# Kernel tuning notes

Measured on AMD Instinct MI355X. Metric: run time of the kernel, lower is better.

Reference implementation:

```python
"""Hybrid parallel-branch decoder trunk (Griffin-style gated merge of four causal token mixers).

Inputs:
  x          (BATCH, SEQ, D_MODEL) float32 residual stream
  norm_g     (DEPTH, D_MODEL)               pre-mixer RMSNorm gains
  w_in       (DEPTH, D_MODEL, IN_COLS)      single combined input projection (all branches + merge gates)
  pool_w     (DEPTH, N_GROUPS, GROUP_W, GROUP_W)  per-group linear map of the pooling mixer
  pool_scale (DEPTH, BRANCH_W)              per-channel scale of the pooling mixer
  conv_w     (DEPTH, CONV_K, BRANCH_W)      depthwise conv (width 31) of the Conformer module
  conv_b     (DEPTH, BRANCH_W)
  conv_ln_g, conv_ln_b (DEPTH, BRANCH_W)    channel LayerNorm after the depthwise conv
  sgu_ln_g, sgu_ln_b   (DEPTH, BRANCH_W)    LayerNorm on the gMLP v half
  sgu_w      (DEPTH, N_GROUPS, CHUNK, CHUNK) per-group causal position-mixing matrices
  sgu_b      (DEPTH, N_GROUPS, CHUNK)       per-position bias of the spatial gating unit
  sc_w       (DEPTH, SHORT_K, BRANCH_W)     depthwise width-3 short conv
  w_branch   (DEPTH, N_BRANCH, BRANCH_W, D_MODEL) per-branch projection to D_MODEL
  w_o        (DEPTH, D_MODEL, D_MODEL)      single output projection after the gated merge
  final_g    (D_MODEL,)                     final RMSNorm gain
Output: (BATCH, SEQ, D_MODEL)
"""
import jax, jax.numpy as jnp
from jax import lax

D_MODEL = 1024
BATCH = 32
SEQ = 2048
DEPTH = 2

N_BRANCH = 4
BRANCH_W = D_MODEL // 2
N_GROUPS = 4
GROUP_W = BRANCH_W // N_GROUPS
POOL_WINDOWS = (2, 4, 8, 16)
CONV_K = 31
SHORT_K = 3
CHUNK = 128
N_PIECES = 12
N_BRANCH_COLS = N_PIECES * BRANCH_W
IN_COLS = N_BRANCH_COLS + N_BRANCH * D_MODEL
RMS_EPS = 1e-6
LN_EPS = 1e-5


def rms_norm(x, g):
    xf = x.astype(jnp.float32)
    y = xf * lax.rsqrt(jnp.mean(xf * xf, axis=-1, keepdims=True) + RMS_EPS)
    return (y * g.astype(jnp.float32)).astype(x.dtype)


def layer_norm(x, g, b):
    xf = x.astype(jnp.float32)
    mu = jnp.mean(xf, axis=-1, keepdims=True)
    var = jnp.mean(jnp.square(xf - mu), axis=-1, keepdims=True)
    y = (xf - mu) * lax.rsqrt(var + LN_EPS)
    return (y * g.astype(jnp.float32) + b.astype(jnp.float32)).astype(x.dtype)


def causal_dwconv(x, w):
    k, c = w.shape
    return lax.conv_general_dilated(
        x, w[:, None, :].astype(x.dtype), window_strides=(1,), padding=[(k - 1, 0)],
        dimension_numbers=("NWC", "WIO", "NWC"), feature_group_count=c)


def pool_mixer(xa, pool_w, pool_scale):
    b, s, _ = xa.shape
    xf = xa.astype(jnp.float32)
    csum = jnp.cumsum(xf, axis=1)
    t = jnp.arange(1, s + 1, dtype=jnp.float32)
    groups = []
    for j, win in enumerate(POOL_WINDOWS):
        cj = csum[..., j * GROUP_W:(j + 1) * GROUP_W]
        prev = jnp.pad(cj, ((0, 0), (win, 0), (0, 0)))[:, :s]
        mean = (cj - prev) / jnp.minimum(t, float(win))[None, :, None]
        groups.append(mean - xf[..., j * GROUP_W:(j + 1) * GROUP_W])
    pooled = jnp.stack(groups, axis=2)
    mixed = jnp.einsum("bsgc,gcd->bsgd", pooled, pool_w.astype(jnp.float32))
    return (mixed.reshape(b, s, BRANCH_W) * pool_scale.astype(jnp.float32)).astype(xa.dtype)


def conformer_conv(a, gb, conv_w, conv_b, ln_g, ln_b):
    y = a * jax.nn.sigmoid(gb)
    y = causal_dwconv(y, conv_w) + conv_b.astype(y.dtype)
    return jax.nn.silu(layer_norm(y, ln_g, ln_b))


def spatial_gating(u, v, ln_g, ln_b, sgu_w, sgu_b):
    b, s, _ = u.shape
    v = layer_norm(v, ln_g, ln_b).reshape(b, s // CHUNK, CHUNK, N_GROUPS, GROUP_W)
    mask = jnp.tril(jnp.ones((CHUNK, CHUNK), dtype=v.dtype))
    ws = sgu_w.astype(v.dtype) * mask[None]
    sp = jnp.einsum("gts,bnsgc->bntgc", ws, v) + sgu_b.T.astype(v.dtype)[None, None, :, :, None]
    return u * sp.reshape(b, s, BRANCH_W)


def short_gated_conv(bg, cg, xs, sc_w):
    return bg * causal_dwconv(cg * xs, sc_w)


def setup_inputs(seed: int = 0) -> dict:
    key = jax.random.key(seed)
    ks = jax.random.split(key, 20)
    f32 = jnp.float32
    nrm = lambda k, shape, scale: jax.random.normal(k, shape, f32) * scale
    return {
        "x": jax.random.normal(ks[0], (BATCH, SEQ, D_MODEL), f32),
        "norm_g": 1.0 + nrm(ks[1], (DEPTH, D_MODEL), 0.02),
        "w_in": nrm(ks[2], (DEPTH, D_MODEL, IN_COLS), D_MODEL ** -0.5),
        "pool_w": nrm(ks[3], (DEPTH, N_GROUPS, GROUP_W, GROUP_W), GROUP_W ** -0.5),
        "pool_scale": 1.0 + nrm(ks[4], (DEPTH, BRANCH_W), 0.02),
        "conv_w": nrm(ks[5], (DEPTH, CONV_K, BRANCH_W), CONV_K ** -0.5),
        "conv_b": nrm(ks[6], (DEPTH, BRANCH_W), 0.01),
        "conv_ln_g": 1.0 + nrm(ks[7], (DEPTH, BRANCH_W), 0.02),
        "conv_ln_b": nrm(ks[8], (DEPTH, BRANCH_W), 0.01),
        "sgu_ln_g": 1.0 + nrm(ks[9], (DEPTH, BRANCH_W), 0.02),
        "sgu_ln_b": nrm(ks[10], (DEPTH, BRANCH_W), 0.01),
        "sgu_w": nrm(ks[11], (DEPTH, N_GROUPS, CHUNK, CHUNK), CHUNK ** -0.5),
        "sgu_b": 1.0 + nrm(ks[12], (DEPTH, N_GROUPS, CHUNK), 0.01),
        "sc_w": nrm(ks[13], (DEPTH, SHORT_K, BRANCH_W), SHORT_K ** -0.5),
        "w_branch": nrm(ks[14], (DEPTH, N_BRANCH, BRANCH_W, D_MODEL), BRANCH_W ** -0.5),
        "w_o": nrm(ks[15], (DEPTH, D_MODEL, D_MODEL), D_MODEL ** -0.5),
        "final_g": 1.0 + nrm(ks[16], (D_MODEL,), 0.02),
    }


def reference(x, norm_g, w_in, pool_w, pool_scale, conv_w, conv_b, conv_ln_g, conv_ln_b,
              sgu_ln_g, sgu_ln_b, sgu_w, sgu_b, sc_w, w_branch, w_o, final_g):
    b, s, d = x.shape
    for l in range(DEPTH):
        h = rms_norm(x, norm_g[l])
        proj = jnp.einsum("bsd,dk->bsk", h, w_in[l].astype(h.dtype))
        (p_x, p_gate, c_a, c_b, c_gate, g_u, g_v, g_gate,
         s_b, s_c, s_x, s_gate) = jnp.split(proj[..., :N_BRANCH_COLS], N_PIECES, axis=-1)
        merge_gates = jax.nn.sigmoid(proj[..., N_BRANCH_COLS:].reshape(b, s, N_BRANCH, d))

        z_pool = pool_mixer(p_x, pool_w[l], pool_scale[l]) * jax.nn.silu(p_gate)
        z_conv = conformer_conv(c_a, c_b, conv_w[l], conv_b[l], conv_ln_g[l], conv_ln_b[l]) * jax.nn.silu(c_gate)
        z_sgu = spatial_gating(g_u, g_v, sgu_ln_g[l], sgu_ln_b[l], sgu_w[l], sgu_b[l]) * jax.nn.silu(g_gate)
        z_sc = short_gated_conv(s_b, s_c, s_x, sc_w[l]) * jax.nn.silu(s_gate)

        z = jnp.stack([z_pool, z_conv, z_sgu, z_sc], axis=2)
        branch_out = jnp.einsum("bsnc,ncd->bsnd", z, w_branch[l].astype(z.dtype))
        merged = jnp.sum(merge_gates * branch_out, axis=2)
        x = x + jnp.einsum("bsd,de->bse", merged, w_o[l].astype(merged.dtype))
    return rms_norm(x, final_g)
```

## Files before the change

### kernel.hip

```cpp
#include <hip/hip_runtime.h>
#include <hip/hip_cooperative_groups.h>
#include <cstdio>
namespace cg = cooperative_groups;

#ifndef MULTI_LAUNCH
#define MULTI_LAUNCH 0
#endif

#ifndef REP_N
#define REP_N 1
#endif
#ifndef REP_A
#define REP_A 1
#endif
#ifndef REP_B
#define REP_B 1
#endif
#ifndef REP_C
#define REP_C 1
#endif
#define REP_M0 1
#define REP_M1 1
#define REP_M2 1
#define REP_M3 1
// ... 100 lines not shown
                        u32x4 w; w.x = cvt_pk_bf16(v0[0], v0[1]); w.y = cvt_pk_bf16(v0[2], v0[3]); w.z = cvt_pk_bf16(v1[0], v1[1]); w.w = cvt_pk_bf16(v1[2], v1[3]);
                        __builtin_nontemporal_store(w, (u32x4*)(rowp + bj * HALF)); } }
        } else {
            const int q = (u.pn - 8) >> 2, sub = (u.pn - 8) & 3; const int slot = (q == 0) ? 2 : (q == 1) ? 7 : (q == 2) ? 6 : 4;
            const int row0 = u.pm * BM + wr * 64 + fr, col0 = sub * HALF + wc * 32 + 8 * fq;
            bf16_t* Op = O + (size_t)slot * TS * BWID;
#pragma unroll
            for (int ai = 0; ai < 2; ++ai)
#pragma unroll
                for (int m = 0; m < 4; ++m) {
                    float f[8];
#pragma unroll
                    for (int n = 0; n < 2; ++n)
#pragma unroll
                        for (int j = 0; j < 4; ++j) { const float av = acc[ai][0][m][n][j], bv = acc[ai][1][m][n][j];
                            const float sg = __builtin_amdgcn_rcpf(1.0f + __builtin_amdgcn_exp2f(bv));
                            f[n * 4 + j] = av * ((q == 1) ? bv : (q == 0) ? sg : bv * sg); }
                    __builtin_nontemporal_store(pack8(f), (u32x4*)(Op + (size_t)(row0 + ai * HALF + m * 16) * BWID + col0)); }
        }
    }
};
struct EpiGateStore {
    static constexpr bool PERM = true;
    static __device__ __forceinline__ bool zero_after(const Unit&) { return true; }
    unsigned char* G;
    __device__ __forceinline__ void operator()(f32x4 (&acc)[2][2][4][2], const Unit& u, int wr, int wc, int fr_, int fq) const {
        int fr = fr_; asm volatile("" : "+v"(fr));
        unsigned char* gb = G + ((size_t)u.pm * 16 + u.pn) * 65536 + (((wr * 4 + wc) * 4 + fq) * 16 + fr) * 16;
        const float c255 = 1.0f / 255.0f;
#pragma unroll
        for (int ai = 0; ai < 2; ++ai)
#pragma unroll
            for (int m = 0; m < 4; ++m) {
                u32x4 w;
#pragma unroll
                for (int bj = 0; bj < 2; ++bj)
#pragma unroll
                    for (int n = 0; n < 2; ++n) { unsigned q = 0u;
#pragma unroll
                        for (int j = 0; j < 4; ++j) q = __builtin_amdgcn_cvt_pk_u8_f32(fmaxf(__builtin_amdgcn_rcpf(__builtin_fmaf(__builtin_amdgcn_exp2f(acc[ai][bj][m][n][j] * 0.03125f), c255, c255)), 1.0f), j, q);
                        w[bj * 2 + n] = q; }
                __builtin_nontemporal_store(w, (u32x4*)(gb + (ai * 4 + m) * 8192));
                __builtin_amdgcn_sched_barrier(0); }
    }
};
struct EpiGate {
    static constexpr bool PERM = true;
    static __device__ __forceinline__ bool zero_after(const Unit& u) { return u.br == 3; }
    const bf16_t* G; bf16_t* merged;
    __device__ __forceinline__ void operator()(f32x4 (&acc)[2][2][4][2], const Unit& u, int wr, int wc, int fr_, int fq) const {
        int fr = fr_; asm volatile("" : "+v"(fr));
        const int lrow0 = wr * 64 + fr, lcol0 = wc * 32 + 8 * fq;
        const int br = u.br;
        const bool lastb = (br == 3);
        const unsigned char* gp0 = (const unsigned char*)G + ((size_t)u.pm * 16 + br * 4 + u.pn) * 65536 + (((wr * 4 + wc) * 4 + fq) * 16 + fr) * 16;
        const unsigned char* gnp = lastb ? gp0 : gp0 + 4 * 65536;
        u32x4 gc[2][4], gn[2][4];
#pragma unroll
        for (int ai = 0; ai < 2; ++ai)
#pragma unroll
            for (int m = 0; m < 4; ++m) { gc[ai][m] = *(const u32x4*)(gp0 + (ai * 4 + m) * 8192); gn[ai][m] = (u32x4){0u, 0u, 0u, 0u}; if (!lastb) gn[ai][m] = *(const u32x4*)(gnp + (ai * 4 + m) * 8192); }
#pragma unroll
        for (int ai = 0; ai < 2; ++ai)
#pragma unroll
            for (int m = 0; m < 4; ++m)
#pragma unroll
                for (int bj = 0; bj < 2; ++bj) {
#pragma unroll
                    for (int n = 0; n < 2; ++n) {
                        const unsigned c = gc[ai][m][bj * 2 + n], d = gn[ai][m][bj * 2 + n];
                        float fc[4], fd[4];
                        fc[0] = (float)(c & 0xffu); fc[1] = (float)((c >> 8) & 0xffu); fc[2] = (float)((c >> 16) & 0xffu); fc[3] = (float)(c >> 24);
                        fd[0] = (float)(d & 0xffu); fd[1] = (float)((d >> 8) & 0xffu); fd[2] = (float)((d >> 16) & 0xffu); fd[3] = (float)(d >> 24);
#pragma unroll
                        for (int j = 0; j < 4; ++j) acc[ai][bj][m][n][j] *= fc[j] * (lastb ? (1.0f / 255.0f) : __builtin_amdgcn_rcpf(fd[j]));
                    }
                    if (lastb) { const f32x4 v0 = acc[ai][bj][m][0], v1 = acc[ai][bj][m][1];
                        u32x4 w; w.x = cvt_pk_bf16(v0[0], v0[1]); w.y = cvt_pk_bf16(v0[2], v0[3]); w.z = cvt_pk_bf16(v1[0], v1[1]); w.w = cvt_pk_bf16(v1[2], v1[3]);
                        *(u32x4*)(merged + ((size_t)u.pm * BM + lrow0 + ai * HALF + m * 16) * DM + u.pn * BM + lcol0 + bj * HALF) = w; }
                }
    }
};
struct EpiRes {
    static constexpr bool PERM = false;
    static __device__ __forceinline__ bool zero_after(const Unit&) { return true; }
    const float* res; float* C; int ldc;
    __device__ __forceinline__ void operator()(const f32x4 (&acc)[2][2][4][2], const Unit& u, int wr, int wc, int fr_, int fq) const {
        int fr = fr_; asm volatile("" : "+v"(fr));
        const int row0 = u.pm * BM + wr * 64 + fr, col0 = u.pn * BM + wc * 32 + 4 * fq;
#pragma unroll
        for (int ai = 0; ai < 2; ++ai)
#pragma unroll
            for (int m = 0; m < 4; ++m) { const size_t off = (size_t)(row0 + ai * HALF + m * 16) * ldc + col0;
                f32x4 rv[2][2];
#pragma unroll
                for (int bj = 0; bj < 2; ++bj)
#pragma unroll
                    for (int n = 0; n < 2; ++n) rv[bj][n] = *(const f32x4*)(res + off + bj * HALF + n * 16);
#pragma unroll
                for (int bj = 0; bj < 2; ++bj)
#pragma unroll
                    for (int n = 0; n < 2; ++n) *(f32x4*)(C + off + bj * HALF + n * 16) = acc[ai][bj][m][n] + rv[bj][n]; }
    }
};

template <int K, size_t B_BR, class Epi, class Sched>
__device__ __forceinline__ void gemm_phase(int wid0, LAS unsigned char* lds, const Gemm g, const Sched& S, const Epi& E) {
    const int tid = otid(wid0), wid = __builtin_amdgcn_readfirstlane(tid >> 6), lane = tid & 63, wr = wid >> 2, wc = wid & 3, fr = lane & 15, fq = lane >> 4;
    constexpr int nt = K / BK;
    unsigned voffA[2], voffB[2];
#pragma unroll
    for (int i = 0; i < 2; ++i) { int R, C; stage_rc(tid * 16 + i * 8192, R, C); const int Rb = Epi::PERM ? ((R & ~31) + perm32(R & 31)) : R;
        voffA[i] = (unsigned)(R * K + C) * 2u; voffB[i] = (unsigned)(Rb * K + C) * 2u; }
    constexpr size_t kstep = (size_t)(BK * 2);
    constexpr size_t hstep = (size_t)HALF * K * 2;
    constexpr size_t tstep = 2 * hstep;
    const unsigned ldsw = (unsigned)wid * 1024u;
    const int aoff = lds_byte(wr * 64 + fr, fq * 8), boff = lds_byte(wc * 32 + fr, fq * 8);
#define PG8_SA(b, h) (((b) * 2 + (h)) * HTB)
#define PG8_SB(b, h) ((4 + (b) * 2 + (h)) * HTB)
#define PG8_STAGE(bufoff, gbase, voff) do { _Pragma("unroll") for (int _i = 0; _i < 2; ++_i) \
        __builtin_amdgcn_global_load_lds((const unsigned*)((const char*)(gbase) + (voff)[_i]), (LAS unsigned*)(lds + (bufoff) + ldsw + _i * 8192), 16, 0, 0); } while (0)
#define PG8_LDA(dst, b, h) do { _Pragma("unroll") for (int m = 0; m < 4; ++m) _Pragma("unroll") for (int k = 0; k < 2; ++k) dst[m][k] = *(const LAS bf16x8*)(lds + PG8_SA(b, h) + aoff + m * 2048 + k * 1024); } while (0)
#define PG8_LDB(dst, b, h) do { _Pragma("unroll") for (int n = 0; n < 2; ++n) _Pragma("unroll") for (int k = 0; k < 2; ++k) dst[n][k] = *(const LAS bf16x8*)(lds + PG8_SB(b, h) + boff + n * 2048 + k * 1024); } while (0)
#define PG8_MMA(ai, bj, At, Bt) do { __builtin_amdgcn_s_setprio(1); _Pragma("unroll") for (int m = 0; m < 4; ++m) _Pragma("unroll") for (int n = 0; n < 2; ++n) _Pragma("unroll") for (int k = 0; k < 2; ++k) \
        acc[ai][bj][m][n] = __builtin_amdgcn_mfma_f32_16x16x32_bf16(Bt[n][k], At[m][k], acc[ai][bj][m][n], 0, 0, 0); __builtin_amdgcn_s_setprio(0); } while (0)
#define PG8_WAIT_V(n) asm volatile("s_waitcnt vmcnt(" #n ")" ::: "memory")
#define PG8_WAIT_L(n) asm volatile("s_waitcnt lgkmcnt(" #n ")" ::: "memory")
#define PG8_BAR __builtin_amdgcn_s_barrier()
#define PG8_SCHED __builtin_amdgcn_sched_barrier(0)
    Unit cur, nxt; int ui = 0;
    if (!S.next(0, cur)) return;
    f32x4 acc[2][2][4][2];
#pragma unroll
    for (int a = 0; a < 2; ++a)
#pragma unroll
        for (int b = 0; b < 2; ++b)
#pragma unroll
            for (int m = 0; m < 4; ++m)
#pragma unroll
                for (int n = 0; n < 2; ++n) acc[a][b][m][n] = (f32x4){0.f, 0.f, 0.f, 0.f};
    bf16x8 At[4][2], B0[2][2], B1[2][2];
    const char* cA = (const char*)g.A + (size_t)cur.pm * tstep + S.aoff(cur); int rb0, rb1; S.brow(cur, rb0, rb1);
    const char* cB = (const char*)g.Bt + (size_t)rb0 * (K * 2) + (size_t)cur.br * B_BR; const char* cBh = (const char*)g.Bt + (size_t)rb1 * (K * 2) + (size_t)cur.br * B_BR;
    PG8_STAGE(PG8_SB(0, 0), cB, voffB); PG8_STAGE(PG8_SA(0, 0), cA, voffA); PG8_STAGE(PG8_SB(0, 1), cBh, voffB); PG8_STAGE(PG8_SA(0, 1), cA + hstep, voffA);
    if (wr == 1) PG8_BAR;
    PG8_WAIT_V(4); PG8_BAR;
    PG8_STAGE(PG8_SB(1, 0), cB + kstep, voffB); PG8_STAGE(PG8_SA(1, 0), cA + kstep, voffA); PG8_STAGE(PG8_SB(1, 1), cBh + kstep, voffB);
    PG8_WAIT_V(6); PG8_BAR;
    for (;;) {
        const bool has_next = S.next(ui + 1, nxt);
        const char* nA = has_next ? (const char*)g.A + (size_t)nxt.pm * tstep + S.aoff(nxt) : cA; int rn0 = 0, rn1 = 0; if (has_next) S.brow(nxt, rn0, rn1);
        const char* nB = has_next ? (const char*)g.Bt + (size_t)rn0 * (K * 2) + (size_t)nxt.br * B_BR : cB; const char* nBh = has_next ? (const char*)g.Bt + (size_t)rn1 * (K * 2) + (size_t)nxt.br * B_BR : cBh;
        for (int t = 0; t < nt; t += 2) {
            const bool last = (t == nt - 2);
            const char* a1 = cA + (size_t)(t + 1) * kstep;
            const char* a2 = last ? nA : cA + (size_t)(t + 2) * kstep; const char* b2 = last ? nB : cB + (size_t)(t + 2) * kstep; const char* b2h = last ? nBh : cBh + (size_t)(t + 2) * kstep;
            const char* a3 = a2 + kstep; const char* b3 = b2 + kstep; const char* b3h = b2h + kstep;
            PG8_LDB(B0, 0, 0); PG8_SCHED; PG8_LDA(At, 0, 0); PG8_STAGE(PG8_SA(1, 1), a1 + hstep, voffA);
            PG8_WAIT_L(8); PG8_BAR; PG8_WAIT_L(0); PG8_MMA(0, 0, At, B0); PG8_BAR; PG8_SCHED;
            PG8_LDB(B1, 0, 1); PG8_STAGE(PG8_SB(0, 0), b2, voffB);
            PG8_BAR; PG8_WAIT_L(0); PG8_MMA(0, 1, At, B1); PG8_BAR;
            PG8_LDA(At, 0, 1); PG8_STAGE(PG8_SA(0, 0), a2, voffA);
            PG8_BAR; PG8_WAIT_L(0); PG8_MMA(1, 0, At, B0); PG8_BAR; PG8_SCHED;
            PG8_STAGE(PG8_SB(0, 1), b2h, voffB);
            PG8_WAIT_V(6); PG8_BAR; PG8_MMA(1, 1, At, B1); PG8_BAR;
            PG8_LDB(B0, 1, 0); PG8_SCHED; PG8_LDA(At, 1, 0); PG8_STAGE(PG8_SA(0, 1), a2 + hstep, voffA);
            PG8_WAIT_L(8); PG8_BAR; PG8_WAIT_L(0); PG8_MMA(0, 0, At, B0); PG8_BAR; PG8_SCHED;
            PG8_LDB(B1, 1, 1); PG8_STAGE(PG8_SB(1, 0), b3, voffB);
            PG8_BAR; PG8_WAIT_L(0); PG8_MMA(0, 1, At, B1); PG8_BAR;
            PG8_LDA(At, 1, 1); PG8_STAGE(PG8_SA(1, 0), a3, voffA);
            PG8_BAR; PG8_WAIT_L(0); PG8_MMA(1, 0, At, B0); PG8_BAR; PG8_SCHED;
            PG8_STAGE(PG8_SB(1, 1), b3h, voffB);
            PG8_WAIT_V(6); PG8_BAR; PG8_MMA(1, 1, At, B1); PG8_BAR;
        }
        E(acc, cur, wr, wc, fr, fq);
        if (!has_next) break;
        if (Epi::zero_after(cur))
#pragma unroll
        for (int a = 0; a < 2; ++a)
#pragma unroll
            for (int b = 0; b < 2; ++b)
#pragma unroll
                for (int m = 0; m < 4; ++m)
#pragma unroll
// ... 38 lines not shown
#define PG8_LDB(dst, b, h) do { _Pragma("unroll") for (int n = 0; n < 2; ++n) dst[n] = *(const LAS i32x8*)(lds + PG8_SB(b, h) + boff + n * 2048); } while (0)
#define PG8_MMA(ai, bj, At, Bt) do { __builtin_amdgcn_s_setprio(1); _Pragma("unroll") for (int m = 0; m < 4; ++m) _Pragma("unroll") for (int n = 0; n < 2; ++n) \
        acc[ai][bj][m][n] = __builtin_amdgcn_mfma_scale_f32_16x16x128_f8f6f4(Bt[n], At[m], acc[ai][bj][m][n], 0, 0, 0, 127, 0, 127); __builtin_amdgcn_s_setprio(0); } while (0)
#define PG8_WAIT_V(n) asm volatile("s_waitcnt vmcnt(" #n ")" ::: "memory")
#define PG8_WAIT_L(n) asm volatile("s_waitcnt lgkmcnt(" #n ")" ::: "memory")
#define PG8_BAR __builtin_amdgcn_s_barrier()
#define PG8_SCHED __builtin_amdgcn_sched_barrier(0)
    Unit cur, nxt; int ui = 0;
    if (!S.next(0, cur)) return;
    f32x4 acc[2][2][4][2];
#pragma unroll
    for (int a = 0; a < 2; ++a)
#pragma unroll
        for (int b = 0; b < 2; ++b)
#pragma unroll
            for (int m = 0; m < 4; ++m)
#pragma unroll
                for (int n = 0; n < 2; ++n) acc[a][b][m][n] = (f32x4){0.f, 0.f, 0.f, 0.f};
    i32x8 At[4], B0[2], B1[2];
    const char* cA = (const char*)g.A + (size_t)cur.pm * tstep + S.aoff(cur); int rb0, rb1; S.brow(cur, rb0, rb1);
    const char* cB = (const char*)g.Bt + (size_t)rb0 * (K * 2) + (size_t)cur.br * B_BR; const char* cBh = (const char*)g.Bt + (size_t)rb1 * (K * 2) + (size_t)cur.br * B_BR;
    PG8_STAGE(PG8_SB(0, 0), cB, voffB); PG8_STAGE(PG8_SA(0, 0), cA, voffA); PG8_STAGE(PG8_SB(0, 1), cBh, voffB); PG8_STAGE(PG8_SA(0, 1), cA + hstep, voffA);
    if (wr == 1) PG8_BAR;
    PG8_WAIT_V(4); PG8_BAR;
    PG8_STAGE(PG8_SB(1, 0), cB + kstep, voffB); PG8_STAGE(PG8_SA(1, 0), cA + kstep, voffA); PG8_STAGE(PG8_SB(1, 1), cBh + kstep, voffB);
    PG8_WAIT_V(6); PG8_BAR;
    for (;;) {
        const bool has_next = S.next(ui + 1, nxt);
        const char* nA = has_next ? (const char*)g.A + (size_t)nxt.pm * tstep + S.aoff(nxt) : cA; int rn0 = 0, rn1 = 0; if (has_next) S.brow(nxt, rn0, rn1);
        const char* nB = has_next ? (const char*)g.Bt + (size_t)rn0 * (K * 2) + (size_t)nxt.br * B_BR : cB; const char* nBh = has_next ? (const char*)g.Bt + (size_t)rn1 * (K * 2) + (size_t)nxt.br * B_BR : cBh;
        for (int t = 0; t < nt; t += 2) {
            const bool last = (t == nt - 2);
            const char* a1 = cA + (size_t)(t + 1) * kstep;
            const char* a2 = last ? nA : cA + (size_t)(t + 2) * kstep; const char* b2 = last ? nB : cB + (size_t)(t + 2) * kstep; const char* b2h = last ? nBh : cBh + (size_t)(t + 2) * kstep;
            const char* a3 = a2 + kstep; const char* b3 = b2 + kstep; const char* b3h = b2h + kstep;
            PG8_LDB(B0, 0, 0); PG8_SCHED; PG8_LDA(At, 0, 0); PG8_STAGE(PG8_SA(1, 1), a1 + hstep, voffA);
            PG8_WAIT_L(8); PG8_BAR; PG8_WAIT_L(0); PG8_MMA(0, 0, At, B0); PG8_BAR; PG8_SCHED;
            PG8_LDB(B1, 0, 1); PG8_STAGE(PG8_SB(0, 0), b2, voffB);
            PG8_BAR; PG8_WAIT_L(0); PG8_MMA(0, 1, At, B1); PG8_BAR;
            PG8_LDA(At, 0, 1); PG8_STAGE(PG8_SA(0, 0), a2, voffA);
            PG8_BAR; PG8_WAIT_L(0); PG8_MMA(1, 0, At, B0); PG8_BAR; PG8_SCHED;
            PG8_STAGE(PG8_SB(0, 1), b2h, voffB);
            PG8_WAIT_V(6); PG8_BAR; PG8_MMA(1, 1, At, B1); PG8_BAR;
            PG8_LDB(B0, 1, 0); PG8_SCHED; PG8_LDA(At, 1, 0); PG8_STAGE(PG8_SA(0, 1), a2 + hstep, voffA);
            PG8_WAIT_L(8); PG8_BAR; PG8_WAIT_L(0); PG8_MMA(0, 0, At, B0); PG8_BAR; PG8_SCHED;
            PG8_LDB(B1, 1, 1); PG8_STAGE(PG8_SB(1, 0), b3, voffB);
            PG8_BAR; PG8_WAIT_L(0); PG8_MMA(0, 1, At, B1); PG8_BAR;
            PG8_LDA(At, 1, 1); PG8_STAGE(PG8_SA(1, 0), a3, voffA);
            PG8_BAR; PG8_WAIT_L(0); PG8_MMA(1, 0, At, B0); PG8_BAR; PG8_SCHED;
            PG8_STAGE(PG8_SB(1, 1), b3h, voffB);
            PG8_WAIT_V(6); PG8_BAR; PG8_MMA(1, 1, At, B1); PG8_BAR;
        }
        { const int t2_ = otid(wid0) & 63; E(acc, cur, wr, wc, t2_ & 15, t2_ >> 4); }
        if (!has_next) break;
        if (Epi::zero_after(cur))
#pragma unroll
        for (int a = 0; a < 2; ++a)
#pragma unroll
            for (int b = 0; b < 2; ++b)
#pragma unroll
                for (int m = 0; m < 4; ++m)
#pragma unroll
                    for (int n = 0; n < 2; ++n) acc[a][b][m][n] = (f32x4){0.f, 0.f, 0.f, 0.f};
        cur = nxt; cA = nA; cB = nB; cBh = nBh; ++ui;
        PG8_SETUP();
    }
    PG8_WAIT_V(0);
    if (wr == 0) PG8_BAR;
    PG8_BAR;
#undef PG8_SETUP
#undef PG8_SA
#undef PG8_SB
#undef PG8_STAGE
#undef PG8_LDA
#undef PG8_LDB
#undef PG8_MMA
#undef PG8_WAIT_V
#undef PG8_WAIT_L
#undef PG8_BAR
#undef PG8_SCHED
}
}

__device__ void phase_norm_bf16(int wid0, const float* __restrict__ xin, const float* __restrict__ g, bf16_t* __restrict__ h, unsigned char* __restrict__ h8, int rows);
struct TJob { const float* src; bf16_t* dst; unsigned char* dst8; int R, C, tr, tc; float scale; };
__device__ __forceinline__ TJob prep_job(const Params& p, int i) {
    bf16_t* win = (bf16_t*)(p.ws + p.o_win); bf16_t* wb = (bf16_t*)(p.ws + p.o_wb); bf16_t* wo = (bf16_t*)(p.ws + p.o_wo); bf16_t* pw = (bf16_t*)(p.ws + p.o_pw);
    constexpr int T_WIN = 16 * 160, T_WB = 8 * 16, T_WO = 16 * 16, T_PW = 4;
    constexpr int N0 = DEPTH * T_WIN, N1 = N0 + 8 * T_WB, N2 = N1 + DEPTH * T_WO;
    TJob j; j.scale = 1.0f; j.dst8 = nullptr;
    if (i < N0) { const int l = i / T_WIN, t = i % T_WIN; j.src = p.in[2] + (size_t)l * DM * INC; j.dst = win + (size_t)l * DM * WINR; j.R = DM; j.C = INC; j.tr = t / 160; j.tc = t % 160;
        const int piece = j.tc >> 3; j.scale = (piece >= 12 || piece == 3 || piece == 7 || piece == 11) ? -1.4426950408889634f : (piece == 5 || piece == 8) ? -0.6931471805599453f : 1.0f;
        if (piece >= 12) { j.dst = nullptr; j.dst8 = p.ws + p.o_wg8 + (size_t)l * 4096 * DM + (size_t)(j.tc - 96) * 64 * DM; j.scale *= 32.0f; } }
    else if (i < N1) { const int k = i - N0, m = k / T_WB, t = k % T_WB; j.src = p.in[14] + (size_t)m * BWID * DM; j.dst = wb + (size_t)m * BWID * DM; j.R = BWID; j.C = DM; j.tr = t / 16; j.tc = t % 16; }
    else if (i < N2) { const int k = i - N1, l = k / T_WO, t = k % T_WO; j.src = p.in[15] + (size_t)l * DM * DM; j.dst = wo + (size_t)l * DM * DM; j.R = DM; j.C = DM; j.tr = t / 16; j.tc = t % 16; }
    else { const int k = i - N2, m = k / T_PW, t = k % T_PW; j.src = p.in[3] + (size_t)m * 128 * 128; j.dst = pw + (size_t)m * 128 * 128; j.R = 128; j.C = 128; j.tr = t / 2; j.tc = t % 2; }
    return j;
}
__device__ void phase_prep(int wid0, const Params& p, LAS unsigned char* lds) {
    LAS float* sm = (LAS float*)lds;
    const int tid = otid(wid0);
    constexpr int NT = DEPTH * 16 * 160 + 8 * 8 * 16 + DEPTH * 16 * 16 + 8 * 4;
    const int lr = tid >> 4, lc = (tid & 15) * 4;
    f32x4 v0, v1;
    int i = blockIdx.x;
    if (i < NT) { const TJob j = prep_job(p, i); const float* sp = j.src + (size_t)(j.tr * 64 + lr) * j.C + j.tc * 64 + lc; v0 = *(const f32x4*)sp; v1 = *(const f32x4*)(sp + (size_t)32 * j.C); }
    for (; i < NT; i += gridDim.x) {
        const TJob j = prep_job(p, i);
#pragma unroll
        for (int e = 0; e < 4; ++e) { sm[lr * 65 + lc + e] = v0[e]; sm[(lr + 32) * 65 + lc + e] = v1[e]; }
        __syncthreads();
        const int in = i + gridDim.x;
        if (in < NT) { const TJob jn = prep_job(p, in); const float* sp = jn.src + (size_t)(jn.tr * 64 + lr) * jn.C + jn.tc * 64 + lc; v0 = *(const f32x4*)sp; v1 = *(const f32x4*)(sp + (size_t)32 * jn.C); }
        { const int c = tid >> 3, r8 = (tid & 7) * 8; float o[8];
#pragma unroll
          for (int e = 0; e < 8; ++e) o[e] = sm[(r8 + e) * 65 + c] * j.scale;
          if (j.dst8) { unsigned w0 = 0u, w1 = 0u; w0 = __builtin_amdgcn_cvt_pk_fp8_f32(o[0], o[1], w0, false); w0 = __builtin_amdgcn_cvt_pk_fp8_f32(o[2], o[3], w0, true); w1 = __builtin_amdgcn_cvt_pk_fp8_f32(o[4], o[5], w1, false); w1 = __builtin_amdgcn_cvt_pk_fp8_f32(o[6], o[7], w1, true);
              *(u32x2*)(j.dst8 + (size_t)c * DM + j.tr * 64 + r8) = (u32x2){w0, w1}; }
          else *(u32x4*)(j.dst + (size_t)(j.tc * 64 + c) * j.R + j.tr * 64 + r8) = pack8(o); }
        __syncthreads();
    }
    const float* sgw = p.in[11]; bf16_t* sw = (bf16_t*)(p.ws + p.o_sw);
    for (int k = blockIdx.x * 512 + tid; k < DEPTH * 4 * 128 * 128; k += gridDim.x * 512) { const int s_ = k & 127, t = (k >> 7) & 127; sw[k] = (s_ <= t) ? f2bf(sgw[k]) : (bf16_t)0; }
    {
        float* sd = (float*)(p.ws + p.o_small); const int gt = blockIdx.x * 512 + tid, gs = gridDim.x * 512;
#define CPY(K, OFF, N) for (int k = gt; k < (N); k += gs) sd[(OFF) + k] = p.in[K][k];
        CPY(1, SM1, 2048) CPY(4, SM4, 1024) CPY(5, SM5, 31744) CPY(6, SM6, 1024) CPY(7, SM7, 1024) CPY(8, SM8, 1024) CPY(9, SM9, 1024) CPY(10, SM10, 1024) CPY(12, SM12, 1024) CPY(13, SM13, 3072) CPY(16, SM16, 1024)
#undef CPY
    }
    phase_norm_bf16(wid0, p.in[0], p.in[1], (bf16_t*)(p.ws + p.o_h), p.ws + p.o_h8, NTOK);
}

__device__ void phase_norm_bf16(int wid0, const float* __restrict__ xin, const float* __restrict__ g, bf16_t* __restrict__ h, unsigned char* __restrict__ h8, int rows) {
    const int tid = otid(wid0), lane = tid & 63, w = tid >> 6;
    float gv[2][8];
    load8f(g + 8 * lane, gv[0]); load8f(g + 512 + 8 * lane, gv[1]);
    for (int row = blockIdx.x * 8 + w; row < rows; row += gridDim.x * 8) {
        const float* xr = xin + (size_t)row * DM + 8 * lane;
        float v[2][8]; load8f(xr, v[0]); load8f(xr + 512, v[1]);
        float ss = 0.f;
#pragma unroll
        for (int i = 0; i < 2; ++i)
#pragma unroll
            for (int j = 0; j < 8; ++j) ss += v[i][j] * v[i][j];
        ss = wave_sum(wid0, ss);
        const float r = rsqrtf(ss * (1.0f / 1024.0f) + 1e-6f);
#pragma unroll
        for (int i = 0; i < 2; ++i) { float o[8];
#pragma unroll
            for (int j = 0; j < 8; ++j) o[j] = v[i][j] * r * gv[i][j];
            *(u32x4*)(h + (size_t)row * DM + 512 * i + 8 * lane) = pack8(o);
            unsigned w0 = 0u, w1 = 0u; w0 = __builtin_amdgcn_cvt_pk_fp8_f32(o[0], o[1], w0, false); w0 = __builtin_amdgcn_cvt_pk_fp8_f32(o[2], o[3], w0, true); w1 = __builtin_amdgcn_cvt_pk_fp8_f32(o[4], o[5], w1, false); w1 = __builtin_amdgcn_cvt_pk_fp8_f32(o[6], o[7], w1, true);
            *(u32x2*)(h8 + (size_t)row * DM + 512 * i + 8 * lane) = (u32x2){w0, w1}; }
    }
}
__device__ void phase_norm_final(int wid0, float* __restrict__ x, const float* __restrict__ g, int rows) {
    const int tid = otid(wid0), lane = tid & 63, w = tid >> 6;
    float gv[2][8];
    load8f(g + 8 * lane, gv[0]); load8f(g + 512 + 8 * lane, gv[1]);
    for (int row = blockIdx.x * 8 + w; row < rows; row += gridDim.x * 8) {
        float* xr = x + (size_t)row * DM + 8 * lane;
        float v[2][8]; load8f(xr, v[0]); load8f(xr + 512, v[1]);
        float ss = 0.f;
#pragma unroll
        for (int i = 0; i < 2; ++i)
#pragma unroll
            for (int j = 0; j < 8; ++j) ss += v[i][j] * v[i][j];
        ss = wave_sum(wid0, ss);
        const float r = rsqrtf(ss * (1.0f / 1024.0f) + 1e-6f);
#pragma unroll
        for (int i = 0; i < 2; ++i) {
            f32x4 a, b;
#pragma unroll
            for (int j = 0; j < 4; ++j) { a[j] = v[i][j] * r * gv[i][j]; b[j] = v[i][4 + j] * r * gv[i][4 + j]; }
            *(f32x4*)(xr + 512 * i) = a; *(f32x4*)(xr + 512 * i + 4) = b; }
    }
}

#define PO(k) ((size_t)(k) * TS * BWID)
__device__ void mix_sc(int wid0, const Params& p, int l, const bf16_t* proj, bf16_t* z3, int r0, int pos0) {
    const int tid = otid(wid0), lane = tid & 63, w = tid >> 6, c0 = lane * 8;
    const float* scw = SMALLP(p, SM13) + (size_t)l * 3 * BWID + c0;
    float w0[8], w1[8], w2[8]; load8f(scw, w0); load8f(scw + BWID, w1); load8f(scw + 2 * BWID, w2);
    const int r = r0 + 16 * w, pos = pos0 + 16 * w;
    const bf16_t* bgp = proj + PO(6) + c0; const bf16_t* cxp = proj + PO(7) + c0;
    u32x4 vb[16], vc[18];
    vc[0] = (u32x4){0u, 0u, 0u, 0u}; vc[1] = vc[0];
    if (pos > 0) { vc[0] = *(const u32x4*)(cxp + (size_t)(r - 2) * BWID); vc[1] = *(const u32x4*)(cxp + (size_t)(r - 1) * BWID); }
#pragma unroll
    for (int jj = 0; jj < 16; ++jj) { vb[jj] = *(const u32x4*)(bgp + (size_t)(r + jj) * BWID); vc[2 + jj] = *(const u32x4*)(cxp + (size_t)(r + jj) * BWID); }
    float p2[8], p1[8];
    unpack8(vc[0], p2); unpack8(vc[1], p1);
#pragma unroll
    for (int jj = 0; jj < 16; ++jj) {
        float b[8], cur[8], o[8]; unpack8(vb[jj], b); unpack8(vc[2 + jj], cur);
#pragma unroll
        for (int j = 0; j < 8; ++j) { o[j] = b[j] * (w0[j] * p2[j] + w1[j] * p1[j] + w2[j] * cur[j]); p2[j] = p1[j]; p1[j] = cur[j]; }
        *(u32x4*)(z3 + (size_t)(r + jj) * BWID + c0) = pack8(o);
    }
}

__device__ void mix_conv(int wid0, const Params& p, int l, const bf16_t* proj, bf16_t* z1, int r0, int pos0, LAS unsigned char* lds) {
    const int tid = otid(wid0), lane = tid & 63, w = tid >> 6, c0 = lane * 8;
    LAS unsigned char* Y = lds; LAS unsigned char* W = lds + 94 * VP;
    const float* cw = SMALLP(p, SM5) + (size_t)l * 31 * BWID;
    float bias[8], lng[8], lnb[8];
    load8f(SMALLP(p, SM6) + (size_t)l * BWID + c0, bias); load8f(SMALLP(p, SM7) + (size_t)l * BWID + c0, lng); load8f(SMALLP(p, SM8) + (size_t)l * BWID + c0, lnb);
    u32x4 la[12];
#define CONV_LOAD(q) do { _Pragma("unroll") for (int i = 0; i < 12; ++i) { const int row = 12 * w + i; const bool valid = (row < 94) && (pos0 + 64 * (q) - 30 + row >= 0); \
        la[i] = (u32x4){0u, 0u, 0u, 0u}; if (valid) la[i] = *(const u32x4*)(proj + (size_t)(r0 + 64 * (q) - 30 + row) * BWID + PO(2) + c0); } } while (0)
    CONV_LOAD(0);
    for (int i = tid; i < 31 * 64; i += 512) { const int k = i >> 6, cgp = i & 63; float f[8]; load8f(cw + k * BWID + cgp * 8, f); *(LAS u32x4*)(W + k * 1024 + cgp * 16) = pack8(f); }
#pragma unroll
    for (int q = 0; q < 2; ++q) {
        const int tr = r0 + 64 * q;
        __syncthreads();
#pragma unroll
        for (int i = 0; i < 12; ++i) { const int row = 12 * w + i; if (row < 94) *(LAS u32x4*)(Y + row * VP + lane * 16) = la[i]; }
        __syncthreads();
        if (q == 0) CONV_LOAD(1);
        u32x4 gtv[8];
#pragma unroll
        for (int j = 0; j < 8; ++j) gtv[j] = *(const u32x4*)(proj + (size_t)(tr + 8 * w + j) * BWID + PO(3) + c0);
        float acc[8][8];
#pragma unroll
        for (int j = 0; j < 8; ++j)
#pragma unroll
            for (int c = 0; c < 8; ++c) acc[j][c] = bias[c];
#pragma unroll 1
        for (int k = 0; k < 31; ++k) {
            float wv[8]; unpack8(*(const LAS u32x4*)(W + k * 1024 + lane * 16), wv);
#pragma unroll
            for (int j = 0; j < 8; ++j) { float yv[8]; unpack8(*(const LAS u32x4*)(Y + (8 * w + j + k) * VP + lane * 16), yv);
#pragma unroll
                for (int c = 0; c < 8; ++c) acc[j][c] += wv[c] * yv[c]; }
        }
#pragma unroll
        for (int j = 0; j < 8; ++j) {
            float s = 0.f, ss = 0.f;
#pragma unroll
            for (int c = 0; c < 8; ++c) { s += acc[j][c]; ss += acc[j][c] * acc[j][c]; }
            s = wave_sum(wid0, s); ss = wave_sum(wid0, ss);
            const float mean = s * (1.0f / 512.0f); const float var = fmaxf(ss * (1.0f / 512.0f) - mean * mean, 0.f); const float rstd = rsqrtf(var + 1e-5f);
            const int row = tr + 8 * w + j;
            float gt[8], o[8]; unpack8(gtv[j], gt);
#pragma unroll
            for (int c = 0; c < 8; ++c) { const float v = (acc[j][c] - mean) * rstd * lng[c] + lnb[c]; o[c] = silu(v) * silu(gt[c]); }
            *(u32x4*)(z1 + (size_t)row * BWID + c0) = pack8(o);
        }
    }
}

#undef CONV_LOAD
__device__ __forceinline__ u32x4 sel4(bool c, const u32x4 a, const u32x4 b) { u32x4 r; r.x = c ? a.x : b.x; r.y = c ? a.y : b.y; r.z = c ? a.z : b.z; r.w = c ? a.w : b.w; return r; }

__device__ void mix_pool(int wid0, const Params& p, int l, const bf16_t* proj, bf16_t* z0, int r0, int pos0, LAS unsigned char* lds) {
    const int tid = otid(wid0), lane = tid & 63, w = tid >> 6, c0 = lane * 8;
    LAS unsigned char* P = lds;
// ... 144 lines not shown
#define XB_XCNT(j)  (256  + 64 * (j))
#define XB_XSUB(j)  (1280 + 64 * (j))
#define XB_XGEN(j)  (2304 + 64 * (j))
#define XB_TOP      3328
#define XB_TOPGEN   3392
#define XCD_BAR_WORDS 3456
#define XB_SPIN_CAP (1u << 20)
__device__ __forceinline__ unsigned xb_ld(unsigned* p)              { return __hip_atomic_load(p, __ATOMIC_RELAXED, __HIP_MEMORY_SCOPE_AGENT); }
__device__ __forceinline__ unsigned xb_add(unsigned* p, unsigned v) { return __hip_atomic_fetch_add(p, v, __ATOMIC_RELAXED, __HIP_MEMORY_SCOPE_AGENT); }
__device__ __forceinline__ unsigned xb_xcc_id() { return (unsigned)__builtin_amdgcn_s_getreg((3 << 11) | 20) & 0xFu; }
#define XB_SPIN(cond, bar) do { unsigned _sp = 0; while (cond) { __builtin_amdgcn_s_sleep(1); \
    if ((++_sp & 255u) == 0u) { if (xb_ld(&(bar)[XB_TMO])) break; if (_sp > XB_SPIN_CAP) { atomicAdd(&(bar)[XB_TMO], 1u); break; } } } } while (0)
struct XcdBarrier { unsigned* bar; unsigned x; volatile LAS unsigned* st; };
__device__ __forceinline__ XcdBarrier xcd_barrier_post(bool first, unsigned* bar, volatile LAS unsigned* st) {
    XcdBarrier b; b.bar = bar; b.x = xb_xcc_id(); b.st = st;
    if (first) (void)xb_add(&bar[XB_XCNT(b.x)], 1u);
    return b;
}
__device__ __forceinline__ void xcd_barrier_complete(unsigned* bar, unsigned x, unsigned& nloc, unsigned& nx) {
    const unsigned G = gridDim.x * gridDim.y * gridDim.z;
    unsigned sum, cnt, mine, sp = 0u;
    for (;;) {
        sum = 0u; cnt = 0u; mine = 0u;
#pragma unroll
        for (unsigned j = 0; j < 16; ++j) { const unsigned c = xb_ld(&bar[XB_XCNT(j)]); sum += c; cnt += (c > 0u) ? 1u : 0u; mine = (j == x) ? c : mine; }
        if (sum == G) break;
        __builtin_amdgcn_s_sleep(1);
        if ((++sp & 255u) == 0u) { if (xb_ld(&bar[XB_TMO])) break; if (sp > XB_SPIN_CAP) { atomicAdd(&bar[XB_TMO], 1u); break; } }
    }
    nloc = mine > 0u ? mine : 1u; nx = cnt > 0u ? cnt : 1u;
}
__device__ __forceinline__ void xcd_barrier(int wid0, const XcdBarrier& b) {
    asm volatile("s_waitcnt vmcnt(0)" ::: "memory");
    __syncthreads();
    if (otid(wid0) == 0) {
        unsigned* bar = b.bar; asm volatile("" : "+s"(bar)); unsigned bx = b.x; asm volatile("" : "+s"(bx));
        __builtin_amdgcn_s_waitcnt(0);
        unsigned nloc = b.st[0], nx = b.st[1];
        if (nloc == 0u) { xcd_barrier_complete(bar, bx, nloc, nx); b.st[0] = nloc; b.st[1] = nx; }
        const unsigned old = xb_add(&bar[XB_XSUB(bx)], 1u);
        const unsigned gen = old / nloc;
        if (old + 1u == (gen + 1u) * nloc) {
            __builtin_amdgcn_fence(__ATOMIC_RELEASE, "agent");
            asm volatile("s_waitcnt vmcnt(0)" ::: "memory");
            const unsigned og = xb_add(&bar[XB_TOP], 1u);
            const unsigned tg = og / nx;
            if (og + 1u == (tg + 1u) * nx) xb_add(&bar[XB_TOPGEN], 1u);
            else XB_SPIN(xb_ld(&bar[XB_TOPGEN]) == tg, bar);
            __builtin_amdgcn_fence(__ATOMIC_ACQUIRE, "agent");
            xb_add(&bar[XB_XGEN(bx)], 1u);
            asm volatile("s_waitcnt vmcnt(0)" ::: "memory");
        } else {
            XB_SPIN(xb_ld(&bar[XB_XGEN(bx)]) == gen, bar);
            __builtin_amdgcn_fence(__ATOMIC_ACQUIRE, "agent");
            asm volatile("s_waitcnt vmcnt(0)" ::: "memory");
        }
    }
    __syncthreads();
}

__global__ void __launch_bounds__(512) mk_forward(Params p) {
    extern __shared__ __attribute__((aligned(16))) unsigned char lds_raw[];
    LAS unsigned char* lds = (LAS unsigned char*)lds_raw;
    cg::grid_group grid = cg::this_grid();
    volatile LAS unsigned* stw = (volatile LAS unsigned*)(lds + LDS_BYTES - 16);
    const int wid0 = __builtin_amdgcn_readfirstlane((int)(threadIdx.x >> 6));
    const bool first = (wid0 == 0 && lane_id() == 0);
    if (first) { stw[0] = 0u; stw[1] = 0u; }
    __syncthreads();
    const XcdBarrier xbar = xcd_barrier_post(first, (unsigned*)(p.ws + p.o_bar), stw);
#define PHASE_ON true
#ifndef XSYNC
#define XSYNC 0
#endif
#define PHASE_END do { if (p.ph_hi > 100000) grid.sync();   xcd_barrier(wid0, xbar); } while (0)
    constexpr int ts = TS;
    bf16_t* win = (bf16_t*)(p.ws + p.o_win); bf16_t* wb = (bf16_t*)(p.ws + p.o_wb); bf16_t* wo = (bf16_t*)(p.ws + p.o_wo);
    bf16_t* h0 = (bf16_t*)(p.ws + p.o_h); bf16_t* proj = (bf16_t*)(p.ws + p.o_proj);

    if (PHASE_ON) phase_prep(wid0, p, lds);
    PHASE_END;
#pragma unroll 1
    for (int l = 0; l < DEPTH; ++l) {
        const float* xin = (l == 0) ? p.in[0] : p.out;
#pragma unroll 1
        for (int s = 0; s < NS; ++s) {
            const size_t tok0 = (size_t)s * ts;
            bf16_t* h = h0 + tok0 * DM; bf16_t* merged = h;
            if (l > 0) { if (PHASE_ON) phase_norm_bf16(wid0, xin + tok0 * DM, SMALLP(p, SM1) + (size_t)l * DM, h, p.ws + p.o_h8 + tok0 * DM, ts);
                PHASE_END; }
            if (PHASE_ON) {
                { pg8::Gemm g{h, win + (size_t)l * DM * WINR}; pg8::OrderA S; S.G = (int)gridDim.x; S.c = (int)blockIdx.x; pg8::EpiProj E{proj}; pg8::gemm_phase<DM, 0>(wid0, lds, g, S, E); }
                { pg8::Gemm g{(const bf16_t*)(p.ws + p.o_h8 + tok0 * DM), (const bf16_t*)(p.ws + p.o_wg8 + (size_t)l * 4096 * DM)}; pg8::Order<TS / 256, 4096 / 256, 1> S{(int)gridDim.x, (int)blockIdx.x};
                  pg8::EpiGateStore E{(unsigned char*)(proj + (size_t)8 * TS * BWID)}; pg8::gemm_phase_f8<DM>(wid0, lds, g, S, E); }
            }
            PHASE_END;
            if (PHASE_ON) phase_mix(wid0, p, l, proj, proj, lds);
            PHASE_END;
            if (PHASE_ON) for (int rep = 0; rep < REP_C; ++rep) { pg8::Gemm g{proj, wb + (size_t)l * 4 * BWID * DM}; pg8::OrderC S; S.G = (int)gridDim.x; S.c = (int)blockIdx.x;
                pg8::EpiGate E{proj + (size_t)8 * TS * BWID, merged}; pg8::gemm_phase<BWID, (size_t)BWID * DM * 2>(wid0, lds, g, S, E); }
            PHASE_END;
            if (PHASE_ON) { pg8::Gemm g{merged, wo + (size_t)l * DM * DM}; pg8::Order<TS / 256, DM / 256, 1> S{(int)gridDim.x, (int)blockIdx.x};
                pg8::EpiRes E{xin + tok0 * DM, p.out + tok0 * DM, DM}; pg8::gemm_phase<DM, 0>(wid0, lds, g, S, E); }
            PHASE_END;
        }
    }
    phase_norm_final(wid0, p.out, SMALLP(p, SM16), NTOK);
}

extern "C" void kernel_launch(void* const* d_in, const int* in_sizes, int n_in, void* d_out, int out_size, void* d_ws, size_t ws_size, hipStream_t stream) {
    static int grid = 0;
    if (grid == 0) {
        int dev = 0, cus = 0, per_cu = 0;
        hipGetDevice(&dev); hipDeviceGetAttribute(&cus, hipDeviceAttributeMultiprocessorCount, dev);
        if (hipFuncSetAttribute((const void*)mk_forward, hipFuncAttributeMaxDynamicSharedMemorySize, LDS_BYTES) != hipSuccess) { fprintf(stderr, "hipFuncSetAttribute failed\n"); grid = -1; return; }
        if (hipOccupancyMaxActiveBlocksPerMultiprocessor(&per_cu, (const void*)mk_forward, 512, LDS_BYTES) != hipSuccess || per_cu < 1) { fprintf(stderr, "occupancy query: %d\n", per_cu); per_cu = 1; }
        (void)hipGetLastError();
        grid = cus * per_cu;
    }
    if (grid < 0) return;
    Params p{};
    for (int i = 0; i < 17; ++i) p.in[i] = (const float*)d_in[i];
    p.out = (float*)d_out; p.ws = (unsigned char*)d_ws;
    size_t o = 0;
    p.o_win = (unsigned)o; o += (size_t)DEPTH * DM * WINR * 2;
    p.o_wg8 = (unsigned)o; o += (size_t)DEPTH * 4096 * DM;
    p.o_h8 = (unsigned)o; o += (size_t)NTOK * DM;
    p.o_wb = (unsigned)o; o += (size_t)DEPTH * 4 * BWID * DM * 2;
    p.o_wo = (unsigned)o; o += (size_t)DEPTH * DM * DM * 2;
    p.o_pw = (unsigned)o; o += (size_t)DEPTH * 4 * 128 * 128 * 2;
    p.o_sw = (unsigned)o; o += (size_t)DEPTH * 4 * 128 * 128 * 2;
    p.o_bar = (unsigned)o; o += 16384;
    p.o_small = (unsigned)o; o += (size_t)SM_TOTAL * 4;
    p.o_h = (unsigned)o; o += (size_t)NTOK * DM * 2;
    p.o_proj = (unsigned)o; o += (size_t)TS * (8 * BWID * 2 + 4096);
    if (o > ws_size) { fprintf(stderr, "kernel_launch: workspace too small: need %zu, have %zu\n", o, ws_size); return; }
    const int nph = 1 + NS * 4 + (DEPTH - 1) * NS * 5 + 1;
    if (hipMemsetAsync((char*)d_ws + p.o_bar, 0, 16384, stream) != hipSuccess) { fprintf(stderr, "kernel_launch: memset failed\n"); return; }
    p.ph_hi = nph;
    void* args[] = {&p};
    hipError_t e = hipLaunchCooperativeKernel((const void*)mk_forward, dim3(grid), dim3(512), args, LDS_BYTES, stream);
    if (e != hipSuccess) fprintf(stderr, "cooperative launch failed: %s (grid %d)\n", hipGetErrorString(e), grid);
}
```

Baseline: 4.165 ms.

## Store residual stream between layers in bf16 instead of fp32

The output-projection epilogue now writes the residual sum as bf16, into the output buffer for layer 0 and into the proj scratch for the last layer. The layer-1 norm and the final RMSNorm read bf16 residuals, and B-side permutation is enabled so each lane writes 8 contiguous columns. This halves residual read/write traffic but rounds the residual stream to bf16, which loses accuracy.

```diff
diff --git a/kernel.hip b/kernel.hip
--- a/kernel.hip
+++ b/kernel.hip
@@ -206,25 +206,27 @@
     }
 };
 struct EpiRes {
-    static constexpr bool PERM = false;
+    static constexpr bool PERM = true;
     static __device__ __forceinline__ bool zero_after(const Unit&) { return true; }
-    const float* res; float* C; int ldc;
-    __device__ __forceinline__ void operator()(const f32x4 (&acc)[2][2][4][2], const Unit& u, int wr, int wc, int fr_, int fq) const {
+    const float* res32; const bf16_t* res16; bf16_t* O;
+    __device__ __forceinline__ void operator()(f32x4 (&acc)[2][2][4][2], const Unit& u, int wr, int wc, int fr_, int fq) const {
         int fr = fr_; asm volatile("" : "+v"(fr));
-        const int row0 = u.pm * BM + wr * 64 + fr, col0 = u.pn * BM + wc * 32 + 4 * fq;
+        const int row0 = u.pm * BM + wr * 64 + fr, col0 = u.pn * BM + wc * 32 + 8 * fq;
+        const bool r16 = (res16 != nullptr);
 #pragma unroll
         for (int ai = 0; ai < 2; ++ai)
 #pragma unroll
-            for (int m = 0; m < 4; ++m) { const size_t off = (size_t)(row0 + ai * HALF + m * 16) * ldc + col0;
-                f32x4 rv[2][2];
-#pragma unroll
-                for (int bj = 0; bj < 2; ++bj)
-#pragma unroll
-                    for (int n = 0; n < 2; ++n) rv[bj][n] = *(const f32x4*)(res + off + bj * HALF + n * 16);
-#pragma unroll
-                for (int bj = 0; bj < 2; ++bj)
-#pragma unroll
-                    for (int n = 0; n < 2; ++n) *(f32x4*)(C + off + bj * HALF + n * 16) = acc[ai][bj][m][n] + rv[bj][n]; }
+            for (int m = 0; m < 4; ++m) { const size_t off = (size_t)(row0 + ai * HALF + m * 16) * DM + col0;
+                float r[2][8];
+#pragma unroll
+                for (int bj = 0; bj < 2; ++bj) {
+                    if (r16) unpack8(*(const u32x4*)(res16 + off + bj * HALF), r[bj]);
+                    else load8f(res32 + off + bj * HALF, r[bj]); }
+#pragma unroll
+                for (int bj = 0; bj < 2; ++bj) { float o[8];
+#pragma unroll
+                    for (int j = 0; j < 4; ++j) { o[j] = acc[ai][bj][m][0][j] + r[bj][j]; o[4 + j] = acc[ai][bj][m][1][j] + r[bj][4 + j]; }
+                    *(u32x4*)(O + off + bj * HALF) = pack8(o); } }
     }
 };
 
@@ -429,7 +431,7 @@
 }
 }
 
-__device__ void phase_norm_bf16(int wid0, const float* __restrict__ xin, const float* __restrict__ g, bf16_t* __restrict__ h, unsigned char* __restrict__ h8, int rows);
+__device__ void phase_norm_bf16(int wid0, const float* __restrict__ xin, const bf16_t* __restrict__ xin16, const float* __restrict__ g, bf16_t* __restrict__ h, unsigned char* __restrict__ h8, int rows);
 struct TJob { const float* src; bf16_t* dst; unsigned char* dst8; int R, C, tr, tc; float scale; };
 __device__ __forceinline__ TJob prep_job(const Params& p, int i) {
     bf16_t* win = (bf16_t*)(p.ws + p.o_win); bf16_t* wb = (bf16_t*)(p.ws + p.o_wb); bf16_t* wo = (bf16_t*)(p.ws + p.o_wo); bf16_t* pw = (bf16_t*)(p.ws + p.o_pw);
@@ -475,16 +477,17 @@
         CPY(1, SM1, 2048) CPY(4, SM4, 1024) CPY(5, SM5, 31744) CPY(6, SM6, 1024) CPY(7, SM7, 1024) CPY(8, SM8, 1024) CPY(9, SM9, 1024) CPY(10, SM10, 1024) CPY(12, SM12, 1024) CPY(13, SM13, 3072) CPY(16, SM16, 1024)
 #undef CPY
     }
-    phase_norm_bf16(wid0, p.in[0], p.in[1], (bf16_t*)(p.ws + p.o_h), p.ws + p.o_h8, NTOK);
-}
-
-__device__ void phase_norm_bf16(int wid0, const float* __restrict__ xin, const float* __restrict__ g, bf16_t* __restrict__ h, unsigned char* __restrict__ h8, int rows) {
+    phase_norm_bf16(wid0, p.in[0], nullptr, p.in[1], (bf16_t*)(p.ws + p.o_h), p.ws + p.o_h8, NTOK);
+}
+
+__device__ void phase_norm_bf16(int wid0, const float* __restrict__ xin, const bf16_t* __restrict__ xin16, const float* __restrict__ g, bf16_t* __restrict__ h, unsigned char* __restrict__ h8, int rows) {
     const int tid = otid(wid0), lane = tid & 63, w = tid >> 6;
     float gv[2][8];
     load8f(g + 8 * lane, gv[0]); load8f(g + 512 + 8 * lane, gv[1]);
     for (int row = blockIdx.x * 8 + w; row < rows; row += gridDim.x * 8) {
-        const float* xr = xin + (size_t)row * DM + 8 * lane;
-        float v[2][8]; load8f(xr, v[0]); load8f(xr + 512, v[1]);
+        float v[2][8];
+        if (xin16) { const bf16_t* xr = xin16 + (size_t)row * DM + 8 * lane; unpack8(*(const u32x4*)xr, v[0]); unpack8(*(const u32x4*)(xr + 512), v[1]); }
+        else { const float* xr = xin + (size_t)row * DM + 8 * lane; load8f(xr, v[0]); load8f(xr + 512, v[1]); }
         float ss = 0.f;
 #pragma unroll
         for (int i = 0; i < 2; ++i)
@@ -501,13 +504,13 @@
             *(u32x2*)(h8 + (size_t)row * DM + 512 * i + 8 * lane) = (u32x2){w0, w1}; }
     }
 }
-__device__ void phase_norm_final(int wid0, float* __restrict__ x, const float* __restrict__ g, int rows) {
+__device__ void phase_norm_final(int wid0, const bf16_t* __restrict__ x, float* __restrict__ out, const float* __restrict__ g, int rows) {
     const int tid = otid(wid0), lane = tid & 63, w = tid >> 6;
     float gv[2][8];
     load8f(g + 8 * lane, gv[0]); load8f(g + 512 + 8 * lane, gv[1]);
     for (int row = blockIdx.x * 8 + w; row < rows; row += gridDim.x * 8) {
-        float* xr = x + (size_t)row * DM + 8 * lane;
-        float v[2][8]; load8f(xr, v[0]); load8f(xr + 512, v[1]);
+        const bf16_t* xr = x + (size_t)row * DM + 8 * lane; float* orow = out + (size_t)row * DM + 8 * lane;
+        float v[2][8]; unpack8(*(const u32x4*)xr, v[0]); unpack8(*(const u32x4*)(xr + 512), v[1]);
         float ss = 0.f;
 #pragma unroll
         for (int i = 0; i < 2; ++i)
@@ -520,7 +523,7 @@
             f32x4 a, b;
 #pragma unroll
             for (int j = 0; j < 4; ++j) { a[j] = v[i][j] * r * gv[i][j]; b[j] = v[i][4 + j] * r * gv[i][4 + j]; }
-            *(f32x4*)(xr + 512 * i) = a; *(f32x4*)(xr + 512 * i + 4) = b; }
+            *(f32x4*)(orow + 512 * i) = a; *(f32x4*)(orow + 512 * i + 4) = b; }
     }
 }
 
@@ -831,12 +834,12 @@
     PHASE_END;
 #pragma unroll 1
     for (int l = 0; l < DEPTH; ++l) {
-        const float* xin = (l == 0) ? p.in[0] : p.out;
+        bf16_t* x1b = (bf16_t*)p.out;
 #pragma unroll 1
         for (int s = 0; s < NS; ++s) {
             const size_t tok0 = (size_t)s * ts;
             bf16_t* h = h0 + tok0 * DM; bf16_t* merged = h;
-            if (l > 0) { if (PHASE_ON) phase_norm_bf16(wid0, xin + tok0 * DM, SMALLP(p, SM1) + (size_t)l * DM, h, p.ws + p.o_h8 + tok0 * DM, ts);
+            if (l > 0) { if (PHASE_ON) phase_norm_bf16(wid0, nullptr, x1b + tok0 * DM, SMALLP(p, SM1) + (size_t)l * DM, h, p.ws + p.o_h8 + tok0 * DM, ts);
                 PHASE_END; }
             if (PHASE_ON) {
                 { pg8::Gemm g{h, win + (size_t)l * DM * WINR}; pg8::OrderA S; S.G = (int)gridDim.x; S.c = (int)blockIdx.x; pg8::EpiProj E{proj}; pg8::gemm_phase<DM, 0>(wid0, lds, g, S, E); }
@@ -850,11 +853,11 @@
                 pg8::EpiGate E{proj + (size_t)8 * TS * BWID, merged}; pg8::gemm_phase<BWID, (size_t)BWID * DM * 2>(wid0, lds, g, S, E); }
             PHASE_END;
             if (PHASE_ON) { pg8::Gemm g{merged, wo + (size_t)l * DM * DM}; pg8::Order<TS / 256, DM / 256, 1> S{(int)gridDim.x, (int)blockIdx.x};
-                pg8::EpiRes E{xin + tok0 * DM, p.out + tok0 * DM, DM}; pg8::gemm_phase<DM, 0>(wid0, lds, g, S, E); }
+                pg8::EpiRes E{(l == 0) ? p.in[0] + tok0 * DM : nullptr, (l == 0) ? nullptr : x1b + tok0 * DM, (l == 0) ? x1b + tok0 * DM : proj + tok0 * DM}; pg8::gemm_phase<DM, 0>(wid0, lds, g, S, E); }
             PHASE_END;
         }
     }
-    phase_norm_final(wid0, p.out, SMALLP(p, SM16), NTOK);
+    phase_norm_final(wid0, proj, p.out, SMALLP(p, SM16), NTOK);
 }
 
 extern "C" void kernel_launch(void* const* d_in, const int* in_sizes, int n_in, void* d_out, int out_size, void* d_ws, size_t ws_size, hipStream_t stream) {
```

Measured after the change: 4.144 ms. Within noise of the previous version (-0.5%).
